# Kernel tuning notes

Measured on AMD Instinct MI355X. Metric: run time of the kernel, lower is better.

Reference implementation:

```python
import jax, jax.numpy as jnp
from jax import lax

D_MODEL = 1024
BATCH = 2
SEQ = 8192
DEPTH = 1

HEAD_DIM = 64
N_RWKV_HEADS = 8
RWKV_WIDTH = N_RWKV_HEADS * HEAD_DIM
DECAY_LORA = 64
AAA_LORA = 64
GATE_LORA = 128
GN_EPS = 64e-5
N_Q_HEADS = 8
N_KV_HEADS = 2
Q_PER_KV = N_Q_HEADS // N_KV_HEADS
ATTN_WIDTH = N_Q_HEADS * HEAD_DIM
KV_WIDTH = N_KV_HEADS * HEAD_DIM
WINDOW = 128
BLOCK = 128
RWKV_COLS = 3 * RWKV_WIDTH + DECAY_LORA + AAA_LORA + GATE_LORA
ATTN_COLS = ATTN_WIDTH + 2 * KV_WIDTH
IN_COLS = RWKV_COLS + ATTN_COLS
MIX_WIDTH = RWKV_WIDTH + ATTN_WIDTH
D_FF = 2816
NORM_EPS = 1e-5


def rms_norm(x, g):
    xf = x.astype(jnp.float32)
    y = xf * lax.rsqrt(jnp.mean(xf * xf, axis=-1, keepdims=True) + NORM_EPS)
    return (y * g.astype(jnp.float32)).astype(x.dtype)


def swiglu(x, w_gate, w_up, w_down):
    return (jax.nn.silu(x @ w_gate) * (x @ w_up)) @ w_down


def rwkv7_time_mix(p, shift_mix, w0, w2, a0, a2, g2, k_k, k_a, r_k, ln_w, ln_b):
    f32 = jnp.float32
    B, S, _ = p.shape
    H, N = N_RWKV_HEADS, HEAD_DIM
    p = p.astype(f32)
    p_prev = jnp.pad(p, ((0, 0), (1, 0), (0, 0)))[:, :-1]
    p = p + (p_prev - p) * shift_mix.astype(f32)
    cuts = [RWKV_WIDTH, 2 * RWKV_WIDTH, 3 * RWKV_WIDTH,
            3 * RWKV_WIDTH + DECAY_LORA, 3 * RWKV_WIDTH + DECAY_LORA + AAA_LORA]
    r, k, v, w_lo, a_lo, g_lo = jnp.split(p, cuts, axis=-1)
    w = -jax.nn.softplus(-(w0.astype(f32) + jnp.tanh(w_lo) @ w2.astype(f32))) - 0.5
    a = jax.nn.sigmoid(a0.astype(f32) + a_lo @ a2.astype(f32))
    g = jax.nn.sigmoid(g_lo) @ g2.astype(f32)
    kk = (k * k_k.astype(f32)).reshape(B, S, H, N)
    kk = kk / jnp.maximum(jnp.sqrt(jnp.sum(kk * kk, axis=-1, keepdims=True)), 1e-12)
    k = k * (1.0 + (a - 1.0) * k_a.astype(f32))
    rh, kh, vh, ah = [t.reshape(B, S, H, N) for t in (r, k, v, a)]
    decay = jnp.exp(-jnp.exp(w)).reshape(B, S, H, N)
    bh = kk * ah

    def step(state, inp):
        r_t, w_t, k_t, v_t, kk_t, b_t = inp
        sa = jnp.einsum('bhvk,bhk->bhv', state, -kk_t)
        state = (state * w_t[:, :, None, :] + sa[..., None] * b_t[:, :, None, :]
                 + v_t[..., None] * k_t[:, :, None, :])
        return state, jnp.einsum('bhvk,bhk->bhv', state, r_t)

    seq_first = lambda t: jnp.moveaxis(t, 1, 0)
    s0 = jnp.zeros((B, H, N, N), f32)
    _, o = lax.scan(step, s0, tuple(seq_first(t) for t in (rh, decay, kh, vh, kk, bh)))
    o = jnp.moveaxis(o, 0, 1)
    mu = jnp.mean(o, axis=-1, keepdims=True)
    var = jnp.mean(jnp.square(o - mu), axis=-1, keepdims=True)
    o = ((o - mu) * lax.rsqrt(var + GN_EPS)).reshape(B, S, RWKV_WIDTH)
    o = o * ln_w.astype(f32) + ln_b.astype(f32)
    bonus = jnp.sum(rh * kh * r_k.astype(f32), axis=-1, keepdims=True) * vh
    return (o + bonus.reshape(B, S, RWKV_WIDTH)) * g


def sliding_window_sink_attention(q, k, v, sinks):
    f32 = jnp.float32
    B, S, _ = q.shape
    nb = S // BLOCK
    qb = q.astype(f32).reshape(B, nb, BLOCK, N_KV_HEADS, Q_PER_KV, HEAD_DIM)
    kb = k.astype(f32).reshape(B, nb, BLOCK, N_KV_HEADS, HEAD_DIM)
    vb = v.astype(f32).reshape(B, nb, BLOCK, N_KV_HEADS, HEAD_DIM)

    def with_prev_block(t):
        prev = jnp.pad(t, ((0, 0), (1, 0), (0, 0), (0, 0), (0, 0)))[:, :-1]
        return jnp.concatenate([prev, t], axis=2)

    kb, vb = with_prev_block(kb), with_prev_block(vb)
    scores = jnp.einsum('bnqhgd,bnkhd->bnhgqk', qb, kb) * (HEAD_DIM ** -0.5)
    qi = jnp.arange(BLOCK)[:, None]
    kj = jnp.arange(2 * BLOCK)[None, :]
    dist = qi + BLOCK - kj
    band = (dist >= 0) & (dist < WINDOW)
    valid = band[None] & ((jnp.arange(nb)[:, None, None] > 0) | (kj[None] >= BLOCK))
    scores = jnp.where(valid[None, :, None, None], scores, -jnp.inf)
    sink = jnp.broadcast_to(sinks.astype(f32).reshape(N_KV_HEADS, Q_PER_KV, 1, 1),
                            scores.shape[:-1] + (1,))
    probs = jax.nn.softmax(jnp.concatenate([scores, sink], axis=-1), axis=-1)[..., :-1]
    out = jnp.einsum('bnhgqk,bnkhd->bnqhgd', probs, vb)
    return out.reshape(B, S, ATTN_WIDTH)


def setup_inputs(seed: int = 0) -> dict:
    key = jax.random.key(seed)
    ks = jax.random.split(key, 26)
    L, D, F, R = DEPTH, D_MODEL, D_FF, RWKV_WIDTH
    nrm = lambda i, shape, scale: scale * jax.random.normal(ks[i], shape, jnp.float32)
    chan = jnp.arange(R, dtype=jnp.float32) / (R - 1)
    w0_base = -5.5 + 5.0 * chan ** 0.85
    return {
        'x': nrm(0, (BATCH, SEQ, D), 1.0),
        'norm_ffn1': 1.0 + nrm(1, (L, D), 0.01),
        'ffn1_gate': nrm(2, (L, D, F), D ** -0.5),
        'ffn1_up': nrm(3, (L, D, F), D ** -0.5),
        'ffn1_down': nrm(4, (L, F, D), F ** -0.5),
        'norm_mix': 1.0 + nrm(5, (L, D), 0.01),
        'w_in': nrm(6, (L, D, IN_COLS), D ** -0.5),
        'b_in_attn': nrm(7, (L, ATTN_COLS), 0.01),
        'rwkv_shift_mix': jax.random.uniform(ks[8], (L, RWKV_COLS), jnp.float32),
        'rwkv_w0': w0_base[None, :] + nrm(9, (L, R), 0.1),
        'rwkv_w2': nrm(10, (L, DECAY_LORA, R), 0.1 * DECAY_LORA ** -0.5),
        'rwkv_a0': nrm(11, (L, R), 0.1),
        'rwkv_a2': nrm(12, (L, AAA_LORA, R), AAA_LORA ** -0.5),
        'rwkv_g2': nrm(13, (L, GATE_LORA, R), GATE_LORA ** -0.5),
        'rwkv_k_k': 0.85 + nrm(14, (L, R), 0.05),
        'rwkv_k_a': 1.0 + nrm(15, (L, R), 0.05),
        'rwkv_r_k': nrm(16, (L, N_RWKV_HEADS, HEAD_DIM), 0.1),
        'rwkv_ln_w': 1.0 + nrm(17, (L, R), 0.01),
        'rwkv_ln_b': nrm(18, (L, R), 0.01),
        'attn_sinks': nrm(19, (L, N_Q_HEADS), 1.0),
        'w_out': nrm(20, (L, MIX_WIDTH, D), 0.5 * MIX_WIDTH ** -0.5),
        'norm_ffn2': 1.0 + nrm(21, (L, D), 0.01),
        'ffn2_gate': nrm(22, (L, D, F), D ** -0.5),
        'ffn2_up': nrm(23, (L, D, F), D ** -0.5),
        'ffn2_down': nrm(24, (L, F, D), F ** -0.5),
        'norm_final': 1.0 + nrm(25, (D,), 0.01),
    }


def reference(x, norm_ffn1, ffn1_gate, ffn1_up, ffn1_down, norm_mix, w_in, b_in_attn,
              rwkv_shift_mix, rwkv_w0, rwkv_w2, rwkv_a0, rwkv_a2, rwkv_g2, rwkv_k_k, rwkv_k_a,
              rwkv_r_k, rwkv_ln_w, rwkv_ln_b, attn_sinks, w_out, norm_ffn2, ffn2_gate, ffn2_up,
              ffn2_down, norm_final):
    for l in range(DEPTH):
        h = rms_norm(x, norm_ffn1[l])
        x = x + 0.5 * swiglu(h, ffn1_gate[l], ffn1_up[l], ffn1_down[l])
        h = rms_norm(x, norm_mix[l])
        p = h @ w_in[l]
        p_rwkv = p[..., :RWKV_COLS]
        p_attn = p[..., RWKV_COLS:] + b_in_attn[l]
        q, k, v = jnp.split(p_attn, [ATTN_WIDTH, ATTN_WIDTH + KV_WIDTH], axis=-1)
        o_rwkv = rwkv7_time_mix(p_rwkv, rwkv_shift_mix[l], rwkv_w0[l], rwkv_w2[l], rwkv_a0[l],
                                rwkv_a2[l], rwkv_g2[l], rwkv_k_k[l], rwkv_k_a[l], rwkv_r_k[l],
                                rwkv_ln_w[l], rwkv_ln_b[l])
        o_attn = sliding_window_sink_attention(q, k, v, attn_sinks[l])
        mixed = jnp.concatenate([o_rwkv.astype(x.dtype), o_attn.astype(x.dtype)], axis=-1)
        x = x + mixed @ w_out[l]
        h = rms_norm(x, norm_ffn2[l])
        x = x + 0.5 * swiglu(h, ffn2_gate[l], ffn2_up[l], ffn2_down[l])
    return rms_norm(x, norm_final)
```

## Files before the change

### kernel.hip

```cpp
#include <hip/hip_runtime.h>
#include <hip/hip_cooperative_groups.h>
#include <cstdio>
#include <cstdint>
namespace cg = cooperative_groups;
namespace pg8 {
#define PG8_LAS __attribute__((address_space(3)))
typedef unsigned short bf16_t;
typedef short bf16x8 __attribute__((ext_vector_type(8)));
typedef float f32x4 __attribute__((ext_vector_type(4)));
typedef unsigned u32x4 __attribute__((ext_vector_type(4)));
constexpr int BM = 256, BK = 64, HALF = 128, HTB = HALF * BK * 2  , STAGE_BYTES = 8 * HTB, NXCD = 8, WGM = 8;

__host__ __device__ __forceinline__ int lds_byte(int r, int c) { const int st = (r >> 4) * 2 + (c >> 5), rr = r & 15, cc = c & 31, ob = rr * 64 + cc * 2; return st * 1024 + (ob ^ (((ob >> 9) & 1) << 5)); }
__host__ __device__ __forceinline__ void stage_rc(int b, int& R, int& C) { const int st = b / 1024, sb = b % 1024, swz = sb ^ (((sb >> 9) & 1) << 5); R = (st >> 1) * 16 + swz / 64; C = (st & 1) * 32 + (swz % 64) / 2; }
__host__ __device__ __forceinline__ int perm32(int rho) { const int n = rho >> 4, i = rho & 15; return 8 * (i >> 2) + 4 * n + (i & 3); }

struct Unit { int pm, pn; };
struct Gemm { const bf16_t* A; const bf16_t* Bt; int M, N, K; };

struct StaticOrder {
    int nM, nN, nwg, G, c;
    __host__ __device__ void init(int M, int N, int G_, int c_) { nM = M / BM; nN = N / BM; nwg = nM * nN; G = G_; c = c_; }
    __host__ __device__ bool next(int i, Unit& u) const {
        const long L = (long)i * G + c; if (L >= nwg) return false;
// ... 294 lines not shown
        if (r < I_GU) { conv_gu(inp(3), inp(1), (bf16*)(ws + WS_WGU1), r, 1, scr, lane); continue; } r -= I_GU;
        if (r < I_DN) { conv_plain(inp(4), FF, DM, nullptr, (bf16*)(ws + WS_WD1), r, scr, lane); continue; } r -= I_DN;
        if (r < I_IN) { conv_plain(inp(6), DM, NIN, inp(5), (bf16*)(ws + WS_WIN), r, scr, lane); continue; } r -= I_IN;
        if (r < I_OUT) { conv_plain(inp(20), DM, DM, nullptr, (bf16*)(ws + WS_WOUT), r, scr, lane); continue; } r -= I_OUT;
        if (r < I_GU) { conv_gu(inp(22), inp(21), (bf16*)(ws + WS_WGU2), r, 0, scr, lane); continue; } r -= I_GU;
        if (r < I_GU) { conv_gu(inp(23), inp(21), (bf16*)(ws + WS_WGU2), r, 1, scr, lane); continue; } r -= I_GU;
        conv_plain(inp(24), FF, DM, nullptr, (bf16*)(ws + WS_WD2), r, scr, lane);
    }
    { bf16* WL = (bf16*)(ws + WS_WL); const float* w2 = inp(10); const float* a2 = inp(12); const float* g2 = inp(13);
      for (int idx = (blockIdx.x * NTHR + TIDX); idx < 1536 * 128; idx += gridDim.x * NTHR) {
          const int n = idx >> 7, k = (idx & 127) * 2; float v0 = 0.f, v1 = 0.f;
          if (n < 512) { if (k < 64) { v0 = w2[k * 512 + n]; v1 = w2[(k + 1) * 512 + n]; } }
          else if (n < 1024) { if (k >= 64 && k < 128) { v0 = a2[(k - 64) * 512 + n - 512]; v1 = a2[(k - 63) * 512 + n - 512]; } }
          else { if (k >= 128) { v0 = g2[(k - 128) * 512 + n - 1024]; v1 = g2[(k - 127) * 512 + n - 1024]; } }
          *(unsigned*)(WL + (size_t)n * 256 + k) = cvt_pk_bf16(v0, v1); } }
    { const float* x = inp(0); bf16* XB = (bf16*)(ws + WS_XB); float* ss0 = (float*)(ws + WS_SS);
      for (int m = gw; m < M; m += NGW) { const f32x4* xr = (const f32x4*)(x + (size_t)m * DM) + lane; float s = 0.f; f32x4 v[4];
#pragma unroll
          for (int j = 0; j < 4; ++j) { v[j] = xr[64 * j]; s += (v[j][0] * v[j][0] + v[j][1] * v[j][1]) + (v[j][2] * v[j][2] + v[j][3] * v[j][3]); }
          s = wave_sum(s);
          v2u* o8 = (v2u*)(XB + (size_t)m * DM) + lane;
#pragma unroll
          for (int j = 0; j < 4; ++j) { v2u w; w.x = cvt_pk_bf16(v[j][0], v[j][1]); w.y = cvt_pk_bf16(v[j][2], v[j][3]); o8[64 * j] = w; }
          if (lane < 16) ss0[(size_t)m * 16 + lane] = (lane == 0) ? s : 0.f; } }
}

__device__ __forceinline__ void r1_phase(const Params& p, int wave) {
    const bf16* P = (const bf16*)(p.ws + WS_BIG); bf16* LIN = (bf16*)(p.ws + WS_LIN); const float* mix = inp(8);
    for (int idx = blockIdx.x * NTHR + TIDX; idx < M * 32; idx += gridDim.x * NTHR) {
        const int row = idx >> 5, g8 = idx & 31, col = 1536 + 8 * g8; const bool hp = (row & (SEQ - 1)) != 0;
        const v4u c = *(const v4u*)(P + (size_t)row * NIN + col); v4u q = (v4u){0u, 0u, 0u, 0u}; if (hp) q = *(const v4u*)(P + (size_t)(row - 1) * NIN + col);
        const f32x4 m0 = *(const f32x4*)(mix + col), m1 = *(const f32x4*)(mix + col + 4);
        float x[8];
#pragma unroll
        for (int e = 0; e < 4; ++e) { const float c0 = bflo(c[e]), c1 = bfhi(c[e]), q0 = bflo(q[e]), q1 = bfhi(q[e]); const float ma = (e < 2) ? m0[2 * e] : m1[2 * e - 4], mb = (e < 2) ? m0[2 * e + 1] : m1[2 * e - 3];
            x[2 * e] = c0 + (q0 - c0) * ma; x[2 * e + 1] = c1 + (q1 - c1) * mb; }
        if (g8 < 8) {
#pragma unroll
            for (int e = 0; e < 8; ++e) x[e] = tanhf(x[e]);
        } else if (g8 >= 16) {
#pragma unroll
            for (int e = 0; e < 8; ++e) x[e] = 1.0f / (1.0f + expf(-x[e]));
        }
        v4u o; o.x = cvt_pk_bf16(x[0], x[1]); o.y = cvt_pk_bf16(x[2], x[3]); o.z = cvt_pk_bf16(x[4], x[5]); o.w = cvt_pk_bf16(x[6], x[7]);
        *(v4u*)(LIN + (size_t)row * 256 + 8 * g8) = o;
    }
}

constexpr int SC_W = 0, SC_B = 1, SC_K = 2, SC_KK = 3, SC_V = 4, SC_R = 5, SC_O = 6, SC_BC = 7;
template <bool P3> __device__ __forceinline__ void scan_load(const Params& p, float* sm, int b, int h, int t0, int wave) {
    const int tid = TIDX, tt = tid >> 3, c8 = (tid & 7) * 8, hc = h * 64 + c8;
    const bf16* P = (const bf16*)(p.ws + WS_BIG); const float* DEC = (const float*)(p.ws + WS_DEC); const bf16* AA = (const bf16*)(p.ws + WS_AA);
    const float* mix = inp(8); const float* k_k = inp(14); const float* k_a = inp(15); const float* r_k = inp(16);
    const int gr = b * SEQ + t0 + tt; const bool hp = (t0 + tt) > 0;
    const bf16* prow = P + (size_t)gr * NIN + hc;
    float r[8], k[8], v[8];
#define SHIFT_LOAD(dst, off) do { const v4u c_ = *(const v4u*)(prow + (off)); v4u q_ = (v4u){0u, 0u, 0u, 0u}; if (hp) q_ = *(const v4u*)(prow + (off) - NIN); \
        const f32x4 m0_ = *(const f32x4*)(mix + hc + (off)), m1_ = *(const f32x4*)(mix + hc + (off) + 4); \
        _Pragma("unroll") for (int e = 0; e < 4; ++e) { const float c0 = bflo(c_[e]), c1 = bfhi(c_[e]), q0 = bflo(q_[e]), q1 = bfhi(q_[e]); const float ma = (e < 2) ? m0_[2 * e] : m1_[2 * e - 4], mb = (e < 2) ? m0_[2 * e + 1] : m1_[2 * e - 3]; \
            dst[2 * e] = c0 + (q0 - c0) * ma; dst[2 * e + 1] = c1 + (q1 - c1) * mb; } } while (0)
    SHIFT_LOAD(k, 512); SHIFT_LOAD(v, 1024);
    if (P3) SHIFT_LOAD(r, 0);
#undef SHIFT_LOAD
    const f32x4 d0 = *(const f32x4*)(DEC + (size_t)gr * RW + hc), d1 = *(const f32x4*)(DEC + (size_t)gr * RW + hc + 4);
    const v4u av = *(const v4u*)(AA + (size_t)gr * RW + hc);
    const f32x4 kk0 = *(const f32x4*)(k_k + hc), kk1 = *(const f32x4*)(k_k + hc + 4), ka0 = *(const f32x4*)(k_a + hc), ka1 = *(const f32x4*)(k_a + hc + 4);
    float a[8], kk[8], kp[8], bb[8]; float ssq = 0.f;
#pragma unroll
    for (int e = 0; e < 4; ++e) { a[2 * e] = bflo(av[e]); a[2 * e + 1] = bfhi(av[e]); }
#pragma unroll
    for (int e = 0; e < 8; ++e) { const float kkw = (e < 4) ? kk0[e] : kk1[e - 4], kaw = (e < 4) ? ka0[e] : ka1[e - 4];
        kk[e] = k[e] * kkw; ssq += kk[e] * kk[e]; kp[e] = k[e] * (1.0f + (a[e] - 1.0f) * kaw); }
    ssq = sum8(ssq);
    const float inv = 1.0f / fmaxf(sqrtf(ssq), 1e-12f);
#pragma unroll
    for (int e = 0; e < 8; ++e) { kk[e] *= inv; bb[e] = kk[e] * a[e]; }
    float* base = sm + tt * 64 + c8;
    *(f32x4*)(base + SC_W * 4096) = d0; *(f32x4*)(base + SC_W * 4096 + 4) = d1;
    *(f32x4*)(base + SC_B * 4096) = (f32x4){bb[0], bb[1], bb[2], bb[3]}; *(f32x4*)(base + SC_B * 4096 + 4) = (f32x4){bb[4], bb[5], bb[6], bb[7]};
    *(f32x4*)(base + SC_K * 4096) = (f32x4){kp[0], kp[1], kp[2], kp[3]}; *(f32x4*)(base + SC_K * 4096 + 4) = (f32x4){kp[4], kp[5], kp[6], kp[7]};
    *(f32x4*)(base + SC_KK * 4096) = (f32x4){kk[0], kk[1], kk[2], kk[3]}; *(f32x4*)(base + SC_KK * 4096 + 4) = (f32x4){kk[4], kk[5], kk[6], kk[7]};
    *(f32x4*)(base + SC_V * 4096) = (f32x4){v[0], v[1], v[2], v[3]}; *(f32x4*)(base + SC_V * 4096 + 4) = (f32x4){v[4], v[5], v[6], v[7]};
    if (P3) {
        *(f32x4*)(base + SC_R * 4096) = (f32x4){r[0], r[1], r[2], r[3]}; *(f32x4*)(base + SC_R * 4096 + 4) = (f32x4){r[4], r[5], r[6], r[7]};
        const f32x4 rk0 = *(const f32x4*)(r_k + hc), rk1 = *(const f32x4*)(r_k + hc + 4); float bc = 0.f;
#pragma unroll
        for (int e = 0; e < 8; ++e) bc += r[e] * kp[e] * ((e < 4) ? rk0[e] : rk1[e - 4]);
        bc = sum8(bc);
        if ((tid & 7) == 0) sm[SC_BC * 4096 + tt] = bc;
    }
}
#define LO2(v) __builtin_shufflevector(v, v, 0, 1)
#define HI2(v) __builtin_shufflevector(v, v, 2, 3)
template <int RPL, bool WITH_O, bool REAL> __device__ __forceinline__ void scan_run(const float* sm, f32x2 (&S)[RPL][2], int cs, int rowbase) {
    typedef float vrow_t __attribute__((ext_vector_type(RPL)));
    const float* st0 = sm + 4 * cs;
    f32x4 w4 = *(const f32x4*)(st0 + SC_W * 4096), b4 = *(const f32x4*)(st0 + SC_B * 4096), kk4 = *(const f32x4*)(st0 + SC_KK * 4096), k4 = w4, r4 = w4;
    if (REAL) k4 = *(const f32x4*)(st0 + SC_K * 4096);
    if (WITH_O) r4 = *(const f32x4*)(st0 + SC_R * 4096);
    vrow_t v4; if (REAL) v4 = *(const vrow_t*)(sm + SC_V * 4096 + rowbase);
#pragma unroll 2
    for (int t = 0; t < 64; ++t) {
        const int tn = (t + 1) & 63;
        const float* st = st0 + tn * 64;
        const f32x4 nw4 = *(const f32x4*)(st + SC_W * 4096), nb4 = *(const f32x4*)(st + SC_B * 4096), nkk4 = *(const f32x4*)(st + SC_KK * 4096);
        f32x4 nk4 = nw4, nr4 = nw4; vrow_t nv4;
        if (REAL) { nk4 = *(const f32x4*)(st + SC_K * 4096); nv4 = *(const vrow_t*)(sm + SC_V * 4096 + tn * 64 + rowbase); }
        if (WITH_O) nr4 = *(const f32x4*)(st + SC_R * 4096);
        const f32x2 w01 = LO2(w4), w23 = HI2(w4), b01 = LO2(b4), b23 = HI2(b4), kk01 = LO2(kk4), kk23 = HI2(kk4), k01 = LO2(k4), k23 = HI2(k4), r01 = LO2(r4), r23 = HI2(r4);
        float oo[RPL];
#pragma unroll
        for (int j = 0; j < RPL; ++j) {
            f32x2 pp = S[j][0] * kk01; pp = S[j][1] * kk23 + pp;
            const float nsa = -sum16(pp[0] + pp[1]);
            const f32x2 nsa2 = (f32x2){nsa, nsa};
            f32x2 t01 = nsa2 * b01, t23 = nsa2 * b23;
            if (REAL) { const f32x2 v2 = (f32x2){v4[j], v4[j]}; t01 = v2 * k01 + t01; t23 = v2 * k23 + t23; }
            S[j][0] = S[j][0] * w01 + t01; S[j][1] = S[j][1] * w23 + t23;
            if (WITH_O) { f32x2 qq = S[j][0] * r01; qq = S[j][1] * r23 + qq; oo[j] = sum16(qq[0] + qq[1]); }
        }
        if (WITH_O) { if (cs == 0) {
#pragma unroll
            for (int j = 0; j < RPL; ++j) ((float*)sm)[SC_O * 4096 + t * 64 + rowbase + j] = oo[j]; } }
        w4 = nw4; b4 = nb4; kk4 = nkk4; k4 = nk4; r4 = nr4; if (REAL) v4 = nv4;
    }
}
__device__ __forceinline__ void scan_pass1(const Params& p, float* sm, int wave, int lane) {
    float* PST = (float*)(p.ws + WS_PST); float* LST = (float*)(p.ws + WS_LST);
    const int cs = lane & 15, rg = lane >> 4; const bool real = wave < 4; const int rowbase = (wave & 3) * 16 + rg * 4;
    constexpr int NU = BATCH * (NCH - 1) * 8;
    for (int u = blockIdx.x; u < NU; u += gridDim.x) {
        const int h = u & 7, bc = u >> 3, c = bc % (NCH - 1), b = bc / (NCH - 1);
        f32x2 S[4][2];
#pragma unroll
        for (int j = 0; j < 4; ++j)
#pragma unroll
            for (int e = 0; e < 4; ++e) S[j][e >> 1][e & 1] = (!real && (rowbase + j == 4 * cs + e)) ? 1.0f : 0.0f;
        for (int sub = 0; sub < 2; ++sub) {
            __syncthreads();
            scan_load<false>(p, sm, b, h, c * CH + sub * 64, wave);
            __syncthreads();
            if (real) scan_run<4, false, true>(sm, S, cs, rowbase); else scan_run<4, false, false>(sm, S, cs, rowbase);
        }
        float* dst = (real ? LST : PST) + ((size_t)((b * NCH + c) * 8 + h)) * 4096 + rowbase * 64 + 4 * cs;
#pragma unroll
        for (int j = 0; j < 4; ++j) *(f32x4*)(dst + j * 64) = (f32x4){S[j][0][0], S[j][0][1], S[j][1][0], S[j][1][1]};
    }
}
__device__ __forceinline__ float rowsum4(float part) {
    const f32x4 z = (f32x4){0.f, 0.f, 0.f, 0.f};
    const f32x4 d = __builtin_amdgcn_mfma_f32_16x16x4f32(1.0f, part, z, 0, 0, 0);
    return d[0];
}
template <bool P3, int TS> __device__ __forceinline__ void scanL_load(const Params& p, float* su, float* bcl, int b, int h, int t0, int tt, int c8, bool bcw) {
    const int hc = h * 64 + c8;
    const bf16* P = (const bf16*)(p.ws + WS_BIG); const float* DEC = (const float*)(p.ws + WS_DEC); const bf16* AA = (const bf16*)(p.ws + WS_AA);
    const float* mix = inp(8); const float* k_k = inp(14); const float* k_a = inp(15); const float* r_k = inp(16);
    const int gr = b * SEQ + t0 + tt; const bool hp = (t0 + tt) > 0;
    const bf16* prow = P + (size_t)gr * NIN + hc;
    float r[8], k[8], v[8];
#define SHIFT_LOAD(dst, off) do { const v4u c_ = *(const v4u*)(prow + (off)); v4u q_ = (v4u){0u, 0u, 0u, 0u}; if (hp) q_ = *(const v4u*)(prow + (off) - NIN); \
        const f32x4 m0_ = *(const f32x4*)(mix + hc + (off)), m1_ = *(const f32x4*)(mix + hc + (off) + 4); \
        _Pragma("unroll") for (int e = 0; e < 4; ++e) { const float c0 = bflo(c_[e]), c1 = bfhi(c_[e]), q0 = bflo(q_[e]), q1 = bfhi(q_[e]); const float ma = (e < 2) ? m0_[2 * e] : m1_[2 * e - 4], mb = (e < 2) ? m0_[2 * e + 1] : m1_[2 * e - 3]; \
            dst[2 * e] = c0 + (q0 - c0) * ma; dst[2 * e + 1] = c1 + (q1 - c1) * mb; } } while (0)
    SHIFT_LOAD(k, 512); SHIFT_LOAD(v, 1024);
    if (P3) SHIFT_LOAD(r, 0);
#undef SHIFT_LOAD
    const f32x4 d0 = *(const f32x4*)(DEC + (size_t)gr * RW + hc), d1 = *(const f32x4*)(DEC + (size_t)gr * RW + hc + 4);
    const v4u av = *(const v4u*)(AA + (size_t)gr * RW + hc);
    const f32x4 kk0 = *(const f32x4*)(k_k + hc), kk1 = *(const f32x4*)(k_k + hc + 4), ka0 = *(const f32x4*)(k_a + hc), ka1 = *(const f32x4*)(k_a + hc + 4);
    float a[8], kk[8], kp[8], bb[8]; float ssq = 0.f;
#pragma unroll
    for (int e = 0; e < 4; ++e) { a[2 * e] = bflo(av[e]); a[2 * e + 1] = bfhi(av[e]); }
#pragma unroll
    for (int e = 0; e < 8; ++e) { const float kkw = (e < 4) ? kk0[e] : kk1[e - 4], kaw = (e < 4) ? ka0[e] : ka1[e - 4];
        kk[e] = k[e] * kkw; ssq += kk[e] * kk[e]; kp[e] = k[e] * (1.0f + (a[e] - 1.0f) * kaw); }
    ssq = sum8(ssq);
    const float inv = 1.0f / fmaxf(sqrtf(ssq), 1e-12f);
#pragma unroll
    for (int e = 0; e < 8; ++e) { kk[e] *= inv; bb[e] = kk[e] * a[e]; }
    constexpr int AS = TS * 64;
    float* base = su + tt * 64 + c8;
    *(f32x4*)(base + SC_W * AS) = d0; *(f32x4*)(base + SC_W * AS + 4) = d1;
    *(f32x4*)(base + SC_B * AS) = (f32x4){bb[0], bb[1], bb[2], bb[3]}; *(f32x4*)(base + SC_B * AS + 4) = (f32x4){bb[4], bb[5], bb[6], bb[7]};
    *(f32x4*)(base + SC_K * AS) = (f32x4){kp[0], kp[1], kp[2], kp[3]}; *(f32x4*)(base + SC_K * AS + 4) = (f32x4){kp[4], kp[5], kp[6], kp[7]};
    *(f32x4*)(base + SC_KK * AS) = (f32x4){kk[0], kk[1], kk[2], kk[3]}; *(f32x4*)(base + SC_KK * AS + 4) = (f32x4){kk[4], kk[5], kk[6], kk[7]};
    *(f32x4*)(base + SC_V * AS) = (f32x4){v[0], v[1], v[2], v[3]}; *(f32x4*)(base + SC_V * AS + 4) = (f32x4){v[4], v[5], v[6], v[7]};
    if (P3) {
        *(f32x4*)(base + SC_R * AS) = (f32x4){r[0], r[1], r[2], r[3]}; *(f32x4*)(base + SC_R * AS + 4) = (f32x4){r[4], r[5], r[6], r[7]};
        const f32x4 rk0 = *(const f32x4*)(r_k + hc), rk1 = *(const f32x4*)(r_k + hc + 4); float bc = 0.f;
#pragma unroll
        for (int e = 0; e < 8; ++e) bc += r[e] * kp[e] * ((e < 4) ? rk0[e] : rk1[e - 4]);
        bc = sum8(bc);
        if (bcw) bcl[tt] = bc;
    }
}
#define LD16(dst, ptr) do { const f32x4 x0_ = *(const f32x4*)(ptr), x1_ = *(const f32x4*)((ptr) + 4), x2_ = *(const f32x4*)((ptr) + 8), x3_ = *(const f32x4*)((ptr) + 12); \
        dst[0] = LO2(x0_); dst[1] = HI2(x0_); dst[2] = LO2(x1_); dst[3] = HI2(x1_); dst[4] = LO2(x2_); dst[5] = HI2(x2_); dst[6] = LO2(x3_); dst[7] = HI2(x3_); } while (0)
template <int RPL, bool WITH_O, bool REAL, int TS> __device__ __forceinline__ void scanL_run(float* su, f32x2 (&S)[RPL][8], int r, int g, int rowbase) {
    constexpr int AS = TS * 64;
#pragma unroll 1
    for (int t = 0; t < TS; ++t) {
        const float* st = su + t * 64 + 16 * g;
        f32x2 w2[8], b2[8], kk2[8], k2[8], r2[8];
        LD16(kk2, st + SC_KK * AS); LD16(w2, st + SC_W * AS); LD16(b2, st + SC_B * AS);
        if (REAL) LD16(k2, st + SC_K * AS);
        if (WITH_O) LD16(r2, st + SC_R * AS);
        float vv[RPL];
#pragma unroll
        for (int j = 0; j < RPL; ++j) vv[j] = REAL ? su[SC_V * AS + t * 64 + rowbase + 16 * j + r] : 0.f;
#pragma unroll
        for (int j = 0; j < RPL; ++j) {
            f32x2 p0 = S[j][0] * kk2[0], p1 = S[j][1] * kk2[1];
#pragma unroll
            for (int i = 2; i < 8; i += 2) { p0 = S[j][i] * kk2[i] + p0; p1 = S[j][i + 1] * kk2[i + 1] + p1; }
            p0 += p1;
            const float nsa = -rowsum4(p0[0] + p0[1]);
            const f32x2 nsa2 = (f32x2){nsa, nsa}, v2 = (f32x2){vv[j], vv[j]};
            f32x2 q0 = (f32x2){0.f, 0.f}, q1 = q0;
#pragma unroll
            for (int i = 0; i < 8; ++i) { f32x2 tt_ = nsa2 * b2[i]; if (REAL) tt_ = v2 * k2[i] + tt_; S[j][i] = S[j][i] * w2[i] + tt_;
                if (WITH_O) { if (i & 1) q1 = S[j][i] * r2[i] + q1; else q0 = S[j][i] * r2[i] + q0; } }
            if (WITH_O) { q0 += q1; const float o = rowsum4(q0[0] + q0[1]); if (g == 0) su[SC_O * AS + t * 64 + rowbase + 16 * j + r] = o; }
        }
    }
}
__device__ __forceinline__ void scanL_pass1(const Params& p, float* sm, int wave) {
    constexpr int TS = 32, SLOT = 5 * TS * 64, NPAIR = BATCH * (NCH - 1) * 8 / 2;
    float* PST = (float*)(p.ws + WS_PST); float* LST = (float*)(p.ws + WS_LST);
    const int lane = lane_id(), tid = (wave << 6) | lane, r = lane & 15, g = lane >> 4, u2 = wave >> 2, wq = wave & 3; const bool real = wq < 2; const int rowbase = (wq & 1) * 32;
    float* su = sm + u2 * SLOT;
    const int ltt = (tid >> 3) & 31, lc8 = (tid & 7) * 8;
    for (int up = blockIdx.x; up < NPAIR; up += gridDim.x) {
        const int u = 2 * up + u2, h = u & 7, bc = u >> 3, c = bc % (NCH - 1), b = bc / (NCH - 1);
        f32x2 S[2][8];
#pragma unroll
        for (int j = 0; j < 2; ++j)
#pragma unroll
            for (int i = 0; i < 8; ++i) { const int row = rowbase + 16 * j + r, col = 16 * g + 2 * i; S[j][i] = (f32x2){(!real && row == col) ? 1.f : 0.f, (!real && row == col + 1) ? 1.f : 0.f}; }
        for (int sub = 0; sub < CH / TS; ++sub) {
            __syncthreads();
            scanL_load<false, TS>(p, su, nullptr, b, h, c * CH + sub * TS, ltt, lc8, false);
            __syncthreads();
            if (real) scanL_run<2, false, true, TS>(su, S, r, g, rowbase); else scanL_run<2, false, false, TS>(su, S, r, g, rowbase);
        }
        float* dst = (real ? LST : PST) + ((size_t)((b * NCH + c) * 8 + h)) * 4096 + 16 * g;
#pragma unroll
        for (int j = 0; j < 2; ++j) { float* d = dst + (rowbase + 16 * j + r) * 64;
#pragma unroll
            for (int i = 0; i < 4; ++i) *(f32x4*)(d + 4 * i) = (f32x4){S[j][2 * i][0], S[j][2 * i][1], S[j][2 * i + 1][0], S[j][2 * i + 1][1]}; }
    }
}
__device__ __forceinline__ void scanL_pass3(const Params& p, float* sm, int wave) {
    constexpr int TS = 16, AS = TS * 64, SLOT = 7 * AS, NQ = BATCH * NCH * 8 / 4;
    const float* LST = (const float*)(p.ws + WS_LST); const bf16* GG = (const bf16*)(p.ws + WS_GG); bf16* MIX = (bf16*)(p.ws + WS_MIX);
    const float* ln_w = inp(17); const float* ln_b = inp(18);
    const int lane = lane_id(), tid = (wave << 6) | lane, r = lane & 15, g = lane >> 4, u4 = wave >> 1, rowbase = (wave & 1) * 32;
    float* su = sm + u4 * SLOT; float* bcl = sm + 4 * SLOT + u4 * TS;
    const int tt = (tid >> 3) & 15, c8 = (tid & 7) * 8;
    for (int uq = blockIdx.x; uq < NQ; uq += gridDim.x) {
        const int u = 4 * uq + u4, h = u & 7, bc = u >> 3, c = bc % NCH, b = bc / NCH, hc = h * 64 + c8;
        f32x2 S[2][8];
#pragma unroll
        for (int j = 0; j < 2; ++j) {
            if (c > 0) { const float* src = LST + ((size_t)((b * NCH + c - 1) * 8 + h)) * 4096 + (rowbase + 16 * j + r) * 64 + 16 * g;
#pragma unroll
                for (int i = 0; i < 4; ++i) { const f32x4 s4 = *(const f32x4*)(src + 4 * i); S[j][2 * i] = LO2(s4); S[j][2 * i + 1] = HI2(s4); } }
            else {
#pragma unroll
                for (int i = 0; i < 8; ++i) S[j][i] = (f32x2){0.f, 0.f}; } }
        for (int sub = 0; sub < CH / TS; ++sub) {
            __syncthreads();
            scanL_load<true, TS>(p, su, bcl, b, h, c * CH + sub * TS, tt, c8, (tid & 7) == 0);
            __syncthreads();
            scanL_run<2, true, true, TS>(su, S, r, g, rowbase);
            __syncthreads();
            const int gr = b * SEQ + c * CH + sub * TS + tt;
            const f32x4 o0 = *(const f32x4*)(su + SC_O * AS + tt * 64 + c8), o1 = *(const f32x4*)(su + SC_O * AS + tt * 64 + c8 + 4);
            const f32x4 v0 = *(const f32x4*)(su + SC_V * AS + tt * 64 + c8), v1 = *(const f32x4*)(su + SC_V * AS + tt * 64 + c8 + 4);
            const float bcv = bcl[tt];
            float mu = ((o0[0] + o0[1]) + (o0[2] + o0[3])) + ((o1[0] + o1[1]) + (o1[2] + o1[3])); mu = sum8(mu) * (1.0f / 64.0f);
            const f32x4 e0 = o0 - mu, e1 = o1 - mu;
            float var = ((e0[0] * e0[0] + e0[1] * e0[1]) + (e0[2] * e0[2] + e0[3] * e0[3])) + ((e1[0] * e1[0] + e1[1] * e1[1]) + (e1[2] * e1[2] + e1[3] * e1[3])); var = sum8(var) * (1.0f / 64.0f);
            const float rs = 1.0f / sqrtf(var + 64e-5f);
            const f32x4 lw0 = *(const f32x4*)(ln_w + hc), lw1 = *(const f32x4*)(ln_w + hc + 4), lb0 = *(const f32x4*)(ln_b + hc), lb1 = *(const f32x4*)(ln_b + hc + 4);
            const v4u gv = *(const v4u*)(GG + (size_t)gr * RW + hc);
            f32x4 y0 = (e0 * rs) * lw0 + lb0 + v0 * bcv, y1 = (e1 * rs) * lw1 + lb1 + v1 * bcv;
            y0[0] *= bflo(gv[0]); y0[1] *= bfhi(gv[0]); y0[2] *= bflo(gv[1]); y0[3] *= bfhi(gv[1]); y1[0] *= bflo(gv[2]); y1[1] *= bfhi(gv[2]); y1[2] *= bflo(gv[3]); y1[3] *= bfhi(gv[3]);
            v4u w; w.x = cvt_pk_bf16(y0[0], y0[1]); w.y = cvt_pk_bf16(y0[2], y0[3]); w.z = cvt_pk_bf16(y1[0], y1[1]); w.w = cvt_pk_bf16(y1[2], y1[3]);
            *(v4u*)(MIX + (size_t)gr * DM + hc) = w;
        }
    }
}

__device__ __forceinline__ void scan_pass2(const Params& p, float* sm, int wave) {
    const float* PST = (const float*)(p.ws + WS_PST); float* LST = (float*)(p.ws + WS_LST);
    const int lane = lane_id(), tid = (wave << 6) | lane, vb = (blockIdx.x & 7) * (gridDim.x >> 3) + (blockIdx.x >> 3);
    if (vb >= 128) return;
    const int chain = vb >> 3, row = (vb & 7) * 8 + wave, b = chain >> 3, h = chain & 7;
    float* Pb = sm; float* Sw = sm + 8192 + wave * 64;
    constexpr int NS = NCH - 1;
#define UOFF(c) ((size_t)((b * NCH + (c)) * 8 + h) * 4096)
#define LDP(X0, X1, LX, c) do { X0 = *(const f32x4*)(PST + UOFF(c) + tid * 8); X1 = *(const f32x4*)(PST + UOFF(c) + tid * 8 + 4); LX = LST[UOFF(c) + row * 64 + lane]; } while (0)
    f32x4 A0, A1, B0, B1, C0, C1; float LA = 0.f, LB = 0.f, LC = 0.f, Lcur;
    __syncthreads();
    LDP(A0, A1, LA, 0);
    *(f32x4*)(Pb + tid * 8) = A0; *(f32x4*)(Pb + tid * 8 + 4) = A1; Lcur = LA;
    Sw[lane] = 0.f;
    LDP(B0, B1, LB, 1); LDP(C0, C1, LC, 2); LDP(A0, A1, LA, 3);
    __syncthreads();
#define P2STEP(c, X0, X1, LX) do { float Lnx = 0.f; \
        if ((c) + 1 < NS) { float* Pn = Pb + (((c) + 1) & 1) * 4096; *(f32x4*)(Pn + tid * 8) = X0; *(f32x4*)(Pn + tid * 8 + 4) = X1; Lnx = LX; } \
        if ((c) + 4 < NS) LDP(X0, X1, LX, (c) + 4); \
        const float* Pc = Pb + ((c) & 1) * 4096 + lane; float a0 = 0.f, a1 = 0.f, a2 = 0.f, a3 = 0.f; \
        _Pragma("unroll") for (int i = 0; i < 64; i += 4) { const f32x4 s4 = *(const f32x4*)(Sw + i); \
            a0 += s4[0] * Pc[(i + 0) * 64]; a1 += s4[1] * Pc[(i + 1) * 64]; a2 += s4[2] * Pc[(i + 2) * 64]; a3 += s4[3] * Pc[(i + 3) * 64]; } \
        const float sn = ((a0 + a1) + (a2 + a3)) + Lcur; LST[UOFF(c) + row * 64 + lane] = sn; Sw[lane] = sn; Lcur = Lnx; \
        __syncthreads(); } while (0)
    for (int c = 0; c < NS; c += 3) { P2STEP(c, B0, B1, LB); P2STEP(c + 1, C0, C1, LC); P2STEP(c + 2, A0, A1, LA); }
    static_assert(NS % 3 == 0, "pass 2 is unrolled by 3");
#undef P2STEP
#undef LDP
#undef UOFF
}
__device__ __forceinline__ void scan_pass3(const Params& p, float* sm, int wave, int lane) {
    const float* LST = (const float*)(p.ws + WS_LST); const bf16* GG = (const bf16*)(p.ws + WS_GG); bf16* MIX = (bf16*)(p.ws + WS_MIX);
    const float* ln_w = inp(17); const float* ln_b = inp(18);
    const int tid = TIDX, cs = lane & 15, rg = lane >> 4, rowbase = wave * 8 + rg * 2;
    constexpr int NU = BATCH * NCH * 8;
    for (int u = blockIdx.x; u < NU; u += gridDim.x) {
        const int h = u & 7, bc = u >> 3, c = bc % NCH, b = bc / NCH;
        f32x2 S[2][2];
        if (c > 0) { const float* src = LST + ((size_t)((b * NCH + c - 1) * 8 + h)) * 4096 + rowbase * 64 + 4 * cs;
#pragma unroll
            for (int j = 0; j < 2; ++j) { const f32x4 s4 = *(const f32x4*)(src + j * 64); S[j][0] = LO2(s4); S[j][1] = HI2(s4); } }
        else {
#pragma unroll
            for (int j = 0; j < 2; ++j) { S[j][0] = (f32x2){0.f, 0.f}; S[j][1] = (f32x2){0.f, 0.f}; } }
        for (int sub = 0; sub < 2; ++sub) {
            __syncthreads();
            scan_load<true>(p, sm, b, h, c * CH + sub * 64, wave);
            __syncthreads();
            scan_run<2, true, true>(sm, S, cs, rowbase);
            __syncthreads();
            const int tt = tid >> 3, c8 = (tid & 7) * 8, hc = h * 64 + c8; const int gr = b * SEQ + c * CH + sub * 64 + tt;
            const f32x4 o0 = *(const f32x4*)(sm + SC_O * 4096 + tt * 64 + c8), o1 = *(const f32x4*)(sm + SC_O * 4096 + tt * 64 + c8 + 4);
            const f32x4 v0 = *(const f32x4*)(sm + SC_V * 4096 + tt * 64 + c8), v1 = *(const f32x4*)(sm + SC_V * 4096 + tt * 64 + c8 + 4);
            const float bcv = sm[SC_BC * 4096 + tt];
            float mu = ((o0[0] + o0[1]) + (o0[2] + o0[3])) + ((o1[0] + o1[1]) + (o1[2] + o1[3])); mu = sum8(mu) * (1.0f / 64.0f);
            const f32x4 e0 = o0 - mu, e1 = o1 - mu;
            float var = ((e0[0] * e0[0] + e0[1] * e0[1]) + (e0[2] * e0[2] + e0[3] * e0[3])) + ((e1[0] * e1[0] + e1[1] * e1[1]) + (e1[2] * e1[2] + e1[3] * e1[3])); var = sum8(var) * (1.0f / 64.0f);
            const float rs = 1.0f / sqrtf(var + 64e-5f);
            const f32x4 lw0 = *(const f32x4*)(ln_w + hc), lw1 = *(const f32x4*)(ln_w + hc + 4), lb0 = *(const f32x4*)(ln_b + hc), lb1 = *(const f32x4*)(ln_b + hc + 4);
            const v4u gv = *(const v4u*)(GG + (size_t)gr * RW + hc);
            f32x4 y0 = (e0 * rs) * lw0 + lb0 + v0 * bcv, y1 = (e1 * rs) * lw1 + lb1 + v1 * bcv;
            y0[0] *= bflo(gv[0]); y0[1] *= bfhi(gv[0]); y0[2] *= bflo(gv[1]); y0[3] *= bfhi(gv[1]); y1[0] *= bflo(gv[2]); y1[1] *= bfhi(gv[2]); y1[2] *= bflo(gv[3]); y1[3] *= bfhi(gv[3]);
            v4u w; w.x = cvt_pk_bf16(y0[0], y0[1]); w.y = cvt_pk_bf16(y0[2], y0[3]); w.z = cvt_pk_bf16(y1[0], y1[1]); w.w = cvt_pk_bf16(y1[2], y1[3]);
            *(v4u*)(MIX + (size_t)gr * DM + hc) = w;
        }
    }
}

constexpr int AT_KS = 0, AT_VT = 256 * 72 * 2, AT_PS = AT_VT + 64 * 280 * 2, AT_PSW = 16 * 168 * 2;
__device__ __forceinline__ void attn_phase(const Params& p, unsigned char* lds, int wave, int lane) {
    const bf16* P = (const bf16*)(p.ws + WS_BIG); bf16* MIX = (bf16*)(p.ws + WS_MIX); const float* sinks = inp(19);
    const int tid = TIDX; bf16* Ks = (bf16*)(lds + AT_KS); bf16* Vt = (bf16*)(lds + AT_VT); bf16* Ps = (bf16*)(lds + AT_PS + wave * AT_PSW);
    const int fr = lane & 15, fq = lane >> 4;
    for (int u = blockIdx.x; u < BATCH * 64 * 2; u += gridDim.x) {
        const int g = u & 1, qb = (u >> 1) & 63, b = u >> 7, q0 = qb * 128;
        __syncthreads();
        { const int key = tid >> 1, half = tid & 1; const bool valid = (qb > 0) || (key >= 128);
          const bf16* src = P + (size_t)(b * SEQ + q0 - 128 + key) * NIN + 1792 + 512 + g * 64 + half * 32;
#pragma unroll
          for (int i = 0; i < 4; ++i) { v4u kx = (v4u){0u, 0u, 0u, 0u}, vx = kx; if (valid) { kx = *(const v4u*)(src + 8 * i); vx = *(const v4u*)(src + 128 + 8 * i); }
              *(v4u*)(Ks + key * 72 + half * 32 + 8 * i) = kx;
#pragma unroll
              for (int e = 0; e < 4; ++e) { const int d = half * 32 + 8 * i + 2 * e; Vt[d * 280 + key] = (bf16)(vx[e] & 0xffffu); Vt[(d + 1) * 280 + key] = (bf16)(vx[e] >> 16); } }
          if (tid < 64 * 3) { const int d = tid / 3, part = tid % 3; *(v4u*)(Vt + d * 280 + 256 + 8 * part) = (v4u){0u, 0u, 0u, 0u}; } }
        __syncthreads();
        for (int hq4 = 0; hq4 < 4; ++hq4) {
            const int hq = g * 4 + hq4; const float sink = sinks[hq];
            const bf16* qp = P + (size_t)(b * SEQ + q0 + 16 * wave + fr) * NIN + 1792 + hq * 64 + 8 * fq;
            const bf16x8 qa0 = *(const bf16x8*)qp, qa1 = *(const bf16x8*)(qp + 32);
            f32x4 sc[9]; float mx[4] = {-1e30f, -1e30f, -1e30f, -1e30f};
#pragma unroll
            for (int nt = 0; nt < 9; ++nt) { const int jt = 16 * (wave + nt); const bf16* kp = Ks + (jt + fr) * 72 + 8 * fq;
                const bf16x8 kb0 = *(const bf16x8*)kp, kb1 = *(const bf16x8*)(kp + 32);
                f32x4 a = (f32x4){0.f, 0.f, 0.f, 0.f}; a = __builtin_amdgcn_mfma_f32_16x16x32_bf16(qa0, kb0, a, 0, 0, 0); a = __builtin_amdgcn_mfma_f32_16x16x32_bf16(qa1, kb1, a, 0, 0, 0);
                const int j = jt + fr;
#pragma unroll
                for (int r = 0; r < 4; ++r) { const int i = 16 * wave + 4 * fq + r, dist = i + 128 - j; const bool ok = (dist >= 0) && (dist < 128) && ((qb > 0) || (j >= 128));
                    a[r] = ok ? a[r] * 0.125f : -1e30f; mx[r] = fmaxf(mx[r], a[r]); }
                sc[nt] = a; }
            float sm_[4];
#pragma unroll
            for (int r = 0; r < 4; ++r) { mx[r] = fmaxf(max16(mx[r]), sink); sm_[r] = 0.f; }
#pragma unroll
            for (int nt = 0; nt < 9; ++nt) {
#pragma unroll
                for (int r = 0; r < 4; ++r) { const float e = __expf(sc[nt][r] - mx[r]); sm_[r] += e; Ps[(4 * fq + r) * 168 + nt * 16 + fr] = (bf16)(cvt_pk_bf16(e, 0.f) & 0xffffu); } }
#pragma unroll
            for (int r = 0; r < 4; ++r) { Ps[(4 * fq + r) * 168 + 144 + fr] = 0; sm_[r] = 1.0f / (sum16(sm_[r]) + __expf(sink - mx[r])); }
            __builtin_amdgcn_fence(__ATOMIC_RELEASE, "wavefront"); asm volatile("s_waitcnt lgkmcnt(0)" ::: "memory");
            f32x4 o[4];
#pragma unroll
            for (int dt = 0; dt < 4; ++dt) o[dt] = (f32x4){0.f, 0.f, 0.f, 0.f};
#pragma unroll
            for (int ks = 0; ks < 5; ++ks) { const bf16x8 pa = *(const bf16x8*)(Ps + fr * 168 + ks * 32 + 8 * fq);
#pragma unroll
                for (int dt = 0; dt < 4; ++dt) { const bf16x8 vb = *(const bf16x8*)(Vt + (dt * 16 + fr) * 280 + 16 * wave + ks * 32 + 8 * fq);
                    o[dt] = __builtin_amdgcn_mfma_f32_16x16x32_bf16(pa, vb, o[dt], 0, 0, 0); } }
            bf16* op = MIX + (size_t)(b * SEQ + q0 + 16 * wave + 4 * fq) * DM + 512 + hq * 64 + fr;
#pragma unroll
            for (int r = 0; r < 4; ++r)
#pragma unroll
                for (int dt = 0; dt < 4; ++dt) op[(size_t)r * DM + dt * 16] = (bf16)(cvt_pk_bf16(o[dt][r] * sm_[r], 0.f) & 0xffffu);
            asm volatile("s_waitcnt lgkmcnt(0)" ::: "memory");
        }
    }
}

__device__ __forceinline__ void final_norm(const Params& p, int wave, int lane) {
    const float* ss3 = (const float*)(p.ws + WS_SS) + (size_t)3 * M * 16; const float* gf = inp(25);
    const int gw = blockIdx.x * NWAVES + wave, NGW = gridDim.x * NWAVES;
    f32x4 gfv[4];
#pragma unroll
    for (int j = 0; j < 4; ++j) gfv[j] = ((const f32x4*)gf)[lane + 64 * j];
    for (int m = gw; m < M; m += NGW) { const float rs = pg8::row_rstd(ss3, m); f32x4* xr = (f32x4*)(p.out + (size_t)m * DM) + lane;
#pragma unroll
        for (int j = 0; j < 4; ++j) { const f32x4 v = xr[64 * j]; xr[64 * j] = v * rs * gfv[j]; } }
}


#define XB_TMO      128
#define XB_XCNT(j)  (256  + 64 * (j))
#define XB_XSUB(j)  (1280 + 64 * (j))
#define XB_XGEN(j)  (2304 + 64 * (j))
#define XB_TOP      3328
#define XB_TOPGEN   3392
// ... 134 lines not shown
```

Measured before the change: 1.316 ms.

## Prefetch next scan tile into registers and cache per-head params in LDS

Splits the RWKV chunk-scan loader into an issue phase (global loads into a register struct) and a store phase (compute and write to LDS). The loads for the next sub-tile are issued before the current tile's scan runs, so their global latency overlaps with it. Per-head constant vectors (mix, k_k, k_a, r_k, ln_w, ln_b) are staged once per chunk in LDS instead of being reloaded every sub-tile. The gate load is also moved into the prefetch. In exchange it uses more registers per thread and more LDS, which may reduce occupancy.

```diff
diff --git a/kernel.hip b/kernel.hip
--- a/kernel.hip
+++ b/kernel.hip
@@ -470,28 +470,44 @@
     const f32x4 d = __builtin_amdgcn_mfma_f32_16x16x4f32(1.0f, part, z, 0, 0, 0);
     return d[0];
 }
-template <bool P3, int TS> __device__ __forceinline__ void scanL_load(const Params& p, float* su, float* bcl, int b, int h, int t0, int tt, int c8, bool bcw) {
-    const int hc = h * 64 + c8;
-    const bf16* P = (const bf16*)(p.ws + WS_BIG); const float* DEC = (const float*)(p.ws + WS_DEC); const bf16* AA = (const bf16*)(p.ws + WS_AA);
-    const float* mix = inp(8); const float* k_k = inp(14); const float* k_a = inp(15); const float* r_k = inp(16);
-    const int gr = b * SEQ + t0 + tt; const bool hp = (t0 + tt) > 0;
-    const bf16* prow = P + (size_t)gr * NIN + hc;
-    float r[8], k[8], v[8];
-#define SHIFT_LOAD(dst, off) do { const v4u c_ = *(const v4u*)(prow + (off)); v4u q_ = (v4u){0u, 0u, 0u, 0u}; if (hp) q_ = *(const v4u*)(prow + (off) - NIN); \
-        const f32x4 m0_ = *(const f32x4*)(mix + hc + (off)), m1_ = *(const f32x4*)(mix + hc + (off) + 4); \
-        _Pragma("unroll") for (int e = 0; e < 4; ++e) { const float c0 = bflo(c_[e]), c1 = bfhi(c_[e]), q0 = bflo(q_[e]), q1 = bfhi(q_[e]); const float ma = (e < 2) ? m0_[2 * e] : m1_[2 * e - 4], mb = (e < 2) ? m0_[2 * e + 1] : m1_[2 * e - 3]; \
-            dst[2 * e] = c0 + (q0 - c0) * ma; dst[2 * e + 1] = c1 + (q1 - c1) * mb; } } while (0)
-    SHIFT_LOAD(k, 512); SHIFT_LOAD(v, 1024);
-    if (P3) SHIFT_LOAD(r, 0);
-#undef SHIFT_LOAD
-    const f32x4 d0 = *(const f32x4*)(DEC + (size_t)gr * RW + hc), d1 = *(const f32x4*)(DEC + (size_t)gr * RW + hc + 4);
-    const v4u av = *(const v4u*)(AA + (size_t)gr * RW + hc);
-    const f32x4 kk0 = *(const f32x4*)(k_k + hc), kk1 = *(const f32x4*)(k_k + hc + 4), ka0 = *(const f32x4*)(k_a + hc), ka1 = *(const f32x4*)(k_a + hc + 4);
+struct ScanRaw { v4u kc, kq, vc, vq, rc, rq, av, gv; f32x4 d0, d1; };
+__device__ __forceinline__ void scanL_params(float* parl, int hc, int c8) {
+    const float* mix = inp(8); const float* k_k = inp(14); const float* k_a = inp(15); const float* r_k = inp(16); const float* ln_w = inp(17); const float* ln_b = inp(18);
+    float* d = parl + c8;
+    *(f32x4*)(d) = *(const f32x4*)(mix + hc); *(f32x4*)(d + 4) = *(const f32x4*)(mix + hc + 4);
+    *(f32x4*)(d + 64) = *(const f32x4*)(mix + 512 + hc); *(f32x4*)(d + 68) = *(const f32x4*)(mix + 512 + hc + 4);
+    *(f32x4*)(d + 128) = *(const f32x4*)(mix + 1024 + hc); *(f32x4*)(d + 132) = *(const f32x4*)(mix + 1024 + hc + 4);
+    *(f32x4*)(d + 192) = *(const f32x4*)(k_k + hc); *(f32x4*)(d + 196) = *(const f32x4*)(k_k + hc + 4);
+    *(f32x4*)(d + 256) = *(const f32x4*)(k_a + hc); *(f32x4*)(d + 260) = *(const f32x4*)(k_a + hc + 4);
+    *(f32x4*)(d + 320) = *(const f32x4*)(r_k + hc); *(f32x4*)(d + 324) = *(const f32x4*)(r_k + hc + 4);
+    *(f32x4*)(d + 384) = *(const f32x4*)(ln_w + hc); *(f32x4*)(d + 388) = *(const f32x4*)(ln_w + hc + 4);
+    *(f32x4*)(d + 448) = *(const f32x4*)(ln_b + hc); *(f32x4*)(d + 452) = *(const f32x4*)(ln_b + hc + 4);
+}
+template <bool P3> __device__ __forceinline__ void scanL_issue(const Params& p, ScanRaw& w, int b, int hc, int tok) {
+    const bf16* P = (const bf16*)(p.ws + WS_BIG); const float* DEC = (const float*)(p.ws + WS_DEC); const bf16* AA = (const bf16*)(p.ws + WS_AA); const bf16* GG = (const bf16*)(p.ws + WS_GG);
+    const int gr = b * SEQ + tok; const bool hp = tok > 0;
+    const bf16* prow = P + (size_t)gr * NIN + hc; const v4u z = (v4u){0u, 0u, 0u, 0u};
+    w.kc = *(const v4u*)(prow + 512); w.kq = hp ? *(const v4u*)(prow + 512 - NIN) : z;
+    w.vc = *(const v4u*)(prow + 1024); w.vq = hp ? *(const v4u*)(prow + 1024 - NIN) : z;
+    if (P3) { w.rc = *(const v4u*)(prow); w.rq = hp ? *(const v4u*)(prow - NIN) : z; w.gv = *(const v4u*)(GG + (size_t)gr * RW + hc); }
+    w.d0 = *(const f32x4*)(DEC + (size_t)gr * RW + hc); w.d1 = *(const f32x4*)(DEC + (size_t)gr * RW + hc + 4);
+    w.av = *(const v4u*)(AA + (size_t)gr * RW + hc);
+}
+__device__ __forceinline__ void shift8(float (&dst)[8], const v4u& c_, const v4u& q_, const f32x4& m0_, const f32x4& m1_) {
+#pragma unroll
+    for (int e = 0; e < 4; ++e) { const float c0 = bflo(c_[e]), c1 = bfhi(c_[e]), q0 = bflo(q_[e]), q1 = bfhi(q_[e]); const float ma = (e < 2) ? m0_[2 * e] : m1_[2 * e - 4], mb = (e < 2) ? m0_[2 * e + 1] : m1_[2 * e - 3];
+        dst[2 * e] = c0 + (q0 - c0) * ma; dst[2 * e + 1] = c1 + (q1 - c1) * mb; }
+}
+template <bool P3, int TS> __device__ __forceinline__ void scanL_store(const ScanRaw& w, const float* parl, float* su, float* bcl, int tt, int c8, bool bcw) {
+    float r[8], k[8], v[8]; const float* pq = parl + c8;
+    shift8(k, w.kc, w.kq, *(const f32x4*)(pq + 64), *(const f32x4*)(pq + 68)); shift8(v, w.vc, w.vq, *(const f32x4*)(pq + 128), *(const f32x4*)(pq + 132));
+    if (P3) shift8(r, w.rc, w.rq, *(const f32x4*)(pq), *(const f32x4*)(pq + 4));
+    const f32x4 qkk0 = *(const f32x4*)(pq + 192), qkk1 = *(const f32x4*)(pq + 196), qka0 = *(const f32x4*)(pq + 256), qka1 = *(const f32x4*)(pq + 260);
     float a[8], kk[8], kp[8], bb[8]; float ssq = 0.f;
 #pragma unroll
-    for (int e = 0; e < 4; ++e) { a[2 * e] = bflo(av[e]); a[2 * e + 1] = bfhi(av[e]); }
-#pragma unroll
-    for (int e = 0; e < 8; ++e) { const float kkw = (e < 4) ? kk0[e] : kk1[e - 4], kaw = (e < 4) ? ka0[e] : ka1[e - 4];
+    for (int e = 0; e < 4; ++e) { a[2 * e] = bflo(w.av[e]); a[2 * e + 1] = bfhi(w.av[e]); }
+#pragma unroll
+    for (int e = 0; e < 8; ++e) { const float kkw = (e < 4) ? qkk0[e] : qkk1[e - 4], kaw = (e < 4) ? qka0[e] : qka1[e - 4];
         kk[e] = k[e] * kkw; ssq += kk[e] * kk[e]; kp[e] = k[e] * (1.0f + (a[e] - 1.0f) * kaw); }
     ssq = sum8(ssq);
     const float inv = 1.0f / fmaxf(sqrtf(ssq), 1e-12f);
@@ -499,16 +515,16 @@
     for (int e = 0; e < 8; ++e) { kk[e] *= inv; bb[e] = kk[e] * a[e]; }
     constexpr int AS = TS * 64;
     float* base = su + tt * 64 + c8;
-    *(f32x4*)(base + SC_W * AS) = d0; *(f32x4*)(base + SC_W * AS + 4) = d1;
+    *(f32x4*)(base + SC_W * AS) = w.d0; *(f32x4*)(base + SC_W * AS + 4) = w.d1;
     *(f32x4*)(base + SC_B * AS) = (f32x4){bb[0], bb[1], bb[2], bb[3]}; *(f32x4*)(base + SC_B * AS + 4) = (f32x4){bb[4], bb[5], bb[6], bb[7]};
     *(f32x4*)(base + SC_K * AS) = (f32x4){kp[0], kp[1], kp[2], kp[3]}; *(f32x4*)(base + SC_K * AS + 4) = (f32x4){kp[4], kp[5], kp[6], kp[7]};
     *(f32x4*)(base + SC_KK * AS) = (f32x4){kk[0], kk[1], kk[2], kk[3]}; *(f32x4*)(base + SC_KK * AS + 4) = (f32x4){kk[4], kk[5], kk[6], kk[7]};
     *(f32x4*)(base + SC_V * AS) = (f32x4){v[0], v[1], v[2], v[3]}; *(f32x4*)(base + SC_V * AS + 4) = (f32x4){v[4], v[5], v[6], v[7]};
     if (P3) {
         *(f32x4*)(base + SC_R * AS) = (f32x4){r[0], r[1], r[2], r[3]}; *(f32x4*)(base + SC_R * AS + 4) = (f32x4){r[4], r[5], r[6], r[7]};
-        const f32x4 rk0 = *(const f32x4*)(r_k + hc), rk1 = *(const f32x4*)(r_k + hc + 4); float bc = 0.f;
-#pragma unroll
-        for (int e = 0; e < 8; ++e) bc += r[e] * kp[e] * ((e < 4) ? rk0[e] : rk1[e - 4]);
+        const f32x4 qrk0 = *(const f32x4*)(pq + 320), qrk1 = *(const f32x4*)(pq + 324); float bc = 0.f;
+#pragma unroll
+        for (int e = 0; e < 8; ++e) bc += r[e] * kp[e] * ((e < 4) ? qrk0[e] : qrk1[e - 4]);
         bc = sum8(bc);
         if (bcw) bcl[tt] = bc;
     }
@@ -556,9 +572,14 @@
         for (int j = 0; j < 2; ++j)
 #pragma unroll
             for (int i = 0; i < 8; ++i) { const int row = rowbase + 16 * j + r, col = 16 * g + 2 * i; S[j][i] = (f32x2){(!real && row == col) ? 1.f : 0.f, (!real && row == col + 1) ? 1.f : 0.f}; }
+        float* parl = sm + 2 * SLOT + u2 * 512;
+        __syncthreads();
+        if (ltt == 0) scanL_params(parl, h * 64 + lc8, lc8);
+        ScanRaw raw; scanL_issue<false>(p, raw, b, h * 64 + lc8, c * CH + ltt);
         for (int sub = 0; sub < CH / TS; ++sub) {
             __syncthreads();
-            scanL_load<false, TS>(p, su, nullptr, b, h, c * CH + sub * TS, ltt, lc8, false);
+            scanL_store<false, TS>(raw, parl, su, nullptr, ltt, lc8, false);
+            if (sub + 1 < CH / TS) scanL_issue<false>(p, raw, b, h * 64 + lc8, c * CH + (sub + 1) * TS + ltt);
             __syncthreads();
             if (real) scanL_run<2, false, true, TS>(su, S, r, g, rowbase); else scanL_run<2, false, false, TS>(su, S, r, g, rowbase);
         }
@@ -587,9 +608,15 @@
             else {
 #pragma unroll
                 for (int i = 0; i < 8; ++i) S[j][i] = (f32x2){0.f, 0.f}; } }
+        float* parl = sm + 4 * SLOT + 64 + u4 * 512;
+        __syncthreads();
+        if (tt == 0) scanL_params(parl, hc, c8);
+        ScanRaw raw; scanL_issue<true>(p, raw, b, hc, c * CH + tt);
         for (int sub = 0; sub < CH / TS; ++sub) {
             __syncthreads();
-            scanL_load<true, TS>(p, su, bcl, b, h, c * CH + sub * TS, tt, c8, (tid & 7) == 0);
+            scanL_store<true, TS>(raw, parl, su, bcl, tt, c8, (tid & 7) == 0);
+            const v4u gv = raw.gv;
+            if (sub + 1 < CH / TS) scanL_issue<true>(p, raw, b, hc, c * CH + (sub + 1) * TS + tt);
             __syncthreads();
             scanL_run<2, true, true, TS>(su, S, r, g, rowbase);
             __syncthreads();
@@ -601,8 +628,7 @@
             const f32x4 e0 = o0 - mu, e1 = o1 - mu;
             float var = ((e0[0] * e0[0] + e0[1] * e0[1]) + (e0[2] * e0[2] + e0[3] * e0[3])) + ((e1[0] * e1[0] + e1[1] * e1[1]) + (e1[2] * e1[2] + e1[3] * e1[3])); var = sum8(var) * (1.0f / 64.0f);
             const float rs = 1.0f / sqrtf(var + 64e-5f);
-            const f32x4 lw0 = *(const f32x4*)(ln_w + hc), lw1 = *(const f32x4*)(ln_w + hc + 4), lb0 = *(const f32x4*)(ln_b + hc), lb1 = *(const f32x4*)(ln_b + hc + 4);
-            const v4u gv = *(const v4u*)(GG + (size_t)gr * RW + hc);
+            const f32x4 lw0 = *(const f32x4*)(parl + 384 + c8), lw1 = *(const f32x4*)(parl + 388 + c8), lb0 = *(const f32x4*)(parl + 448 + c8), lb1 = *(const f32x4*)(parl + 452 + c8);
             f32x4 y0 = (e0 * rs) * lw0 + lb0 + v0 * bcv, y1 = (e1 * rs) * lw1 + lb1 + v1 * bcv;
             y0[0] *= bflo(gv[0]); y0[1] *= bfhi(gv[0]); y0[2] *= bflo(gv[1]); y0[3] *= bfhi(gv[1]); y1[0] *= bflo(gv[2]); y1[1] *= bfhi(gv[2]); y1[2] *= bflo(gv[3]); y1[3] *= bfhi(gv[3]);
             v4u w; w.x = cvt_pk_bf16(y0[0], y0[1]); w.y = cvt_pk_bf16(y0[2], y0[3]); w.z = cvt_pk_bf16(y1[0], y1[1]); w.w = cvt_pk_bf16(y1[2], y1[3]);
```

After: 1.292 ms. About the same (-1.8%).
